# Kernel tuning notes

Measured on AMD Instinct MI355X. Metric: run time of the kernel, lower is better.

## Reference

```python
import math
import jax, jax.numpy as jnp
from jax import lax
import numpy as np

D_MODEL = 2048
BATCH = 1
SEQ = 8192
DEPTH = 2
DEC_BATCH = 16
DEC_SEQ = 2048

PLE_DIM = 256
GRID_W = 64
QBLK = 128
N_BRANCH = 4
H_A = 4
DK_A = 64
DV_A = 128
H_B = 4
Q_RANK_B = 512
KV_RANK_B = 512
DN_B = 128
DR_B = 64
DV_B = 128
H_C = 4
KV_C = 2
DH_C = 128
H_D = 4
DH_D = 128
DILATIONS = ((128, 1), (512, 4), (2048, 16))
N_DIL = 3
BRANCH_W = 512
D_FF = 4 * D_MODEL
N_BUCKETS = 32
REL_MAX_DIST = 1024
N_BIAS_HEADS = H_A + N_DIL * H_D
ROPE_THETA = 10000.0
NORM_EPS = 1e-6
NEG_INF = -1e30
IN_SIZES = (H_A * 2 * DK_A, H_A * 2 * DK_A, H_A * DV_A,
            Q_RANK_B, KV_RANK_B, DR_B,
            H_C * DH_C, KV_C * DH_C, KV_C * DH_C,
            N_DIL * H_D * DH_D, H_D * DH_D, H_D * DH_D)
IN_SPLITS = tuple(int(s) for s in np.cumsum(IN_SIZES)[:-1])
IN_WIDTH = int(sum(IN_SIZES))


def rms_norm(x, g):
    xf = x.astype(jnp.float32)
    y = xf * lax.rsqrt(jnp.mean(xf * xf, axis=-1, keepdims=True) + NORM_EPS)
    return (y * g).astype(x.dtype)


def rel_bucket(rel):
    half = N_BUCKETS // 2
    exact = half // 2
    n = jnp.abs(rel)
    nf = jnp.maximum(n, 1).astype(jnp.float32)
    large = exact + (jnp.log(nf / exact) / math.log(REL_MAX_DIST / exact) * (half - exact)).astype(jnp.int32)
    large = jnp.minimum(large, half - 1)
    return jnp.where(rel > 0, half, 0) + jnp.where(n < exact, n, large)


def rope(x, pos):
    d = x.shape[-1]
    half = d // 2
    inv = jnp.power(ROPE_THETA, -2.0 * jnp.arange(half, dtype=jnp.float32) / d)
    ang = pos[:, None] * inv[None, :]
    cos = jnp.cos(ang)[:, None, :]
    sin = jnp.sin(ang)[:, None, :]
    x1 = x[..., :half].astype(jnp.float32)
    x2 = x[..., half:].astype(jnp.float32)
    return jnp.concatenate([x1 * cos - x2 * sin, x2 * cos + x1 * sin], axis=-1).astype(x.dtype)


def axial_rope(x, row, col):
    half = x.shape[-1] // 2
    return jnp.concatenate([rope(x[..., :half], row), rope(x[..., half:], col)], axis=-1)


def dense_attention(q, k, v, bias_tbl, scale):
    B, S, Hk, G, dk = q.shape
    T = k.shape[1]
    nb = S // QBLK
    qb = q.reshape(B, nb, QBLK, Hk, G, dk).transpose(1, 0, 2, 3, 4, 5)
    kpos = jnp.arange(T, dtype=jnp.int32)

    def one(args):
        qblk, idx = args
        s = jnp.einsum('bqhgd,bkhd->bhgqk', qblk, k, preferred_element_type=jnp.float32) * scale
        if bias_tbl is not None:
            qpos = idx * QBLK + jnp.arange(QBLK, dtype=jnp.int32)
            bucket = rel_bucket(kpos[None, :] - qpos[:, None])
            s = s + bias_tbl[bucket].transpose(2, 3, 0, 1)
        p = jax.nn.softmax(s, axis=-1)
        return jnp.einsum('bhgqk,bkhd->bqhgd', p.astype(v.dtype), v)

    o = lax.map(one, (qb, jnp.arange(nb, dtype=jnp.int32)))
    return o.transpose(1, 0, 2, 3, 4, 5).reshape(B, S, Hk, G, v.shape[-1])


def dilated_band_attention(q, k, v, window, dil, bias_tbl, scale):
    B, S, H, d = q.shape
    half = window // (2 * dil)
    L = S // dil
    nb = -(-L // half)
    Lp = nb * half

    def to_sub(x):
        return x.reshape(B, L, dil, H, x.shape[-1]).transpose(0, 2, 1, 3, 4)

    qs = jnp.pad(to_sub(q), ((0, 0), (0, 0), (0, Lp - L), (0, 0), (0, 0))).reshape(B, dil, nb, half, H, d)

    def key_blocks(x):
        xp = jnp.pad(to_sub(x), ((0, 0), (0, 0), (half, Lp - L + half), (0, 0), (0, 0)))
        xb = xp.reshape(B, dil, nb + 2, half, H, x.shape[-1])
        return jnp.concatenate([xb[:, :, :-2], xb[:, :, 1:-1], xb[:, :, 2:]], axis=3)

    kb = key_blocks(k)
    vb = key_blocks(v)
    s = jnp.einsum('brnqhd,brnkhd->brnhqk', qs, kb, preferred_element_type=jnp.float32) * scale
    qi = jnp.arange(half, dtype=jnp.int32)[:, None]
    kj = jnp.arange(3 * half, dtype=jnp.int32)[None, :]
    rel = kj - half - qi
    bias = bias_tbl[rel_bucket(rel * dil)].transpose(2, 0, 1)
    kpos = (jnp.arange(nb, dtype=jnp.int32)[:, None] - 1) * half + kj
    valid = (kpos >= 0) & (kpos < L)
    mask = (jnp.abs(rel) <= half)[None] & valid[:, None, :]
    s = jnp.where(mask[:, None], s + bias, NEG_INF)
    lse = jax.nn.logsumexp(s, axis=-1)
    p = jnp.exp(s - lse[..., None])
    o = jnp.einsum('brnhqk,brnkhd->brnqhd', p.astype(v.dtype), vb)
    o = o.reshape(B, dil, Lp, H, d)[:, :, :L].transpose(0, 2, 1, 3, 4).reshape(B, S, H, d)
    lse = lse.transpose(0, 1, 2, 4, 3).reshape(B, dil, Lp, H)[:, :, :L].transpose(0, 2, 1, 3).reshape(B, S, H)
    return o, lse


def diff_attention(aq, ak, av, q_g, k_g, lq1, lk1, lq2, lk2, out_g, bias_tbl, lam_init):
    B, S, _ = aq.shape
    q = rms_norm(aq.reshape(B, S, H_A, 2, DK_A), q_g)
    k = rms_norm(ak.reshape(B, S, H_A, 2, DK_A), k_g)
    v = av.reshape(B, S, H_A, DV_A)
    tbl = bias_tbl[:, :, None]
    o1 = dense_attention(q[:, :, :, 0, None], k[:, :, :, 0], v, tbl, DK_A ** -0.5)
    o2 = dense_attention(q[:, :, :, 1, None], k[:, :, :, 1], v, tbl, DK_A ** -0.5)
    lam = (jnp.exp(jnp.sum(lq1.astype(jnp.float32) * lk1.astype(jnp.float32)))
           - jnp.exp(jnp.sum(lq2.astype(jnp.float32) * lk2.astype(jnp.float32))) + lam_init)
    o = (o1 - lam.astype(o1.dtype) * o2)[:, :, :, 0]
    o = rms_norm(o, out_g) * (1.0 - lam_init)
    return o.reshape(B, S, H_A * DV_A)


def latent_attention(cq, ckv, kr, cq_g, ckv_g, w_uq, w_ukv, q_g, k_g, pos):
    B, S, _ = cq.shape
    q = (rms_norm(cq, cq_g) @ w_uq).reshape(B, S, H_B, DN_B + DR_B)
    kv = (rms_norm(ckv, ckv_g) @ w_ukv).reshape(B, S, H_B, DN_B + DV_B)
    k_nope = kv[..., :DN_B]
    v = kv[..., DN_B:]
    k = jnp.concatenate([k_nope, jnp.broadcast_to(kr[:, :, None, :], (B, S, H_B, DR_B))], axis=-1)
    q = rms_norm(q, q_g)
    k = rms_norm(k, k_g)
    q = jnp.concatenate([q[..., :DN_B], rope(q[..., DN_B:], pos)], axis=-1)
    k = jnp.concatenate([k[..., :DN_B], rope(k[..., DN_B:], pos)], axis=-1)
    o = dense_attention(q[:, :, :, None], k, v, None, (DN_B + DR_B) ** -0.5)
    return o.reshape(B, S, H_B * DV_B)


def axial_gqa(cq, ck, cv, q_g, k_g, row, col):
    B, S, _ = cq.shape
    q = axial_rope(rms_norm(cq.reshape(B, S, H_C, DH_C), q_g), row, col)
    k = axial_rope(rms_norm(ck.reshape(B, S, KV_C, DH_C), k_g), row, col)
    v = cv.reshape(B, S, KV_C, DH_C)
    o = dense_attention(q.reshape(B, S, KV_C, H_C // KV_C, DH_C), k, v, None, DH_C ** -0.5)
    return o.reshape(B, S, H_C * DH_C)


def dilated_mixture(dq, dk, dv, q_g, k_g, bias_tbl):
    B, S, _ = dq.shape
    q = rms_norm(dq.reshape(B, S, N_DIL, H_D, DH_D), q_g)
    k = rms_norm(dk.reshape(B, S, H_D, DH_D), k_g)
    v = dv.reshape(B, S, H_D, DH_D)
    outs = []
    lses = []
    for g, (window, dil) in enumerate(DILATIONS):
        o, l = dilated_band_attention(q[:, :, g], k, v, window, dil,
                                      bias_tbl[:, g * H_D:(g + 1) * H_D], DH_D ** -0.5)
        outs.append(o)
        lses.append(l)
    w = jax.nn.softmax(jnp.stack(lses), axis=0)
    o = jnp.einsum('gbsh,gbshd->bshd', w.astype(v.dtype), jnp.stack(outs))
    return o.reshape(B, S, H_D * DH_D)


def setup_inputs(seed: int = 0) -> dict:
    key = jax.random.key(seed)
    ks = iter(jax.random.split(key, 40))
    f32 = jnp.float32

    def nrm(shape, scale):
        return jax.random.normal(next(ks), shape, f32) * scale

    def gain(shape):
        return 1.0 + 0.1 * jax.random.normal(next(ks), shape, f32)

    return {
        'x_prompt': nrm((BATCH, SEQ, D_MODEL), 1.0),
        'x_sample': nrm((DEC_BATCH, DEC_SEQ, D_MODEL), 1.0),
        'p_prompt': nrm((DEPTH, BATCH, SEQ, PLE_DIM), 1.0),
        'p_sample': nrm((DEPTH, DEC_BATCH, DEC_SEQ, PLE_DIM), 1.0),
        'rel_bias': nrm((N_BUCKETS, N_BIAS_HEADS), 0.5),
        'norm_mix': gain((DEPTH, D_MODEL)),
        'w_in': nrm((DEPTH, D_MODEL, IN_WIDTH), D_MODEL ** -0.5),
        'a_q_norm': gain((DEPTH, DK_A)),
        'a_k_norm': gain((DEPTH, DK_A)),
        'a_lambda_q1': nrm((DEPTH, DK_A), 0.1),
        'a_lambda_k1': nrm((DEPTH, DK_A), 0.1),
        'a_lambda_q2': nrm((DEPTH, DK_A), 0.1),
        'a_lambda_k2': nrm((DEPTH, DK_A), 0.1),
        'a_out_norm': gain((DEPTH, DV_A)),
        'b_cq_norm': gain((DEPTH, Q_RANK_B)),
        'b_ckv_norm': gain((DEPTH, KV_RANK_B)),
        'b_w_uq': nrm((DEPTH, Q_RANK_B, H_B * (DN_B + DR_B)), Q_RANK_B ** -0.5),
        'b_w_ukv': nrm((DEPTH, KV_RANK_B, H_B * (DN_B + DV_B)), KV_RANK_B ** -0.5),
        'b_q_norm': gain((DEPTH, DN_B + DR_B)),
        'b_k_norm': gain((DEPTH, DN_B + DR_B)),
        'c_q_norm': gain((DEPTH, DH_C)),
        'c_k_norm': gain((DEPTH, DH_C)),
        'd_q_norm': gain((DEPTH, DH_D)),
        'd_k_norm': gain((DEPTH, DH_D)),
        'w_gate': nrm((DEPTH, N_BRANCH, D_MODEL, D_MODEL), D_MODEL ** -0.5),
        'w_branch': nrm((DEPTH, N_BRANCH, BRANCH_W, D_MODEL), BRANCH_W ** -0.5),
        'w_out': nrm((DEPTH, D_MODEL, D_MODEL), D_MODEL ** -0.5),
        'norm_ffn': gain((DEPTH, D_MODEL)),
        'w_ff1': nrm((DEPTH, D_MODEL, D_FF), D_MODEL ** -0.5),
        'w_ff2': nrm((DEPTH, D_FF, D_MODEL), D_FF ** -0.5),
        'norm_ple': gain((DEPTH, D_MODEL)),
        'w_ple_gate': nrm((DEPTH, D_MODEL, D_MODEL), D_MODEL ** -0.5),
        'w_ple_proj': nrm((DEPTH, PLE_DIM, D_MODEL), PLE_DIM ** -0.5),
    }


def reference(x_prompt, x_sample, p_prompt, p_sample, rel_bias, norm_mix, w_in,
# ... rest of the reference not shown
```

## Files before the change

### kernel.hip

```cpp
#include <hip/hip_runtime.h>
#include <hip/hip_cooperative_groups.h>
#include <cstdio>
#include <cstdint>
namespace cg = cooperative_groups;

#ifndef COOP
#define COOP 1
#endif
#ifndef ATTN_V2
#define ATTN_V2 1
#endif

#define LAS __attribute__((address_space(3)))
typedef unsigned short bf16_t;
typedef short bf16x8 __attribute__((ext_vector_type(8)));
typedef float f32x4 __attribute__((ext_vector_type(4)));
typedef float f32x16 __attribute__((ext_vector_type(16)));
typedef unsigned u32x4 __attribute__((ext_vector_type(4)));
typedef unsigned u32x2 __attribute__((ext_vector_type(2)));
typedef float f32x4u __attribute__((ext_vector_type(4), aligned(4)));

constexpr int DM = 2048, TALL = 40960, TP = 8192, SS = 2048;
constexpr int NP = 5120;
constexpr int TCM = 24576;
constexpr int NVT = 1280;
constexpr int DFF = 8192;
constexpr int PC_AQ = 0, PC_AK = 512, PC_BCQ = 1024, PC_BCKV = 1536, PC_CQ = 2048, PC_CK = 2560, PC_DQ = 2816, PC_DK = 4352, PC_BKR = 4864;
constexpr float LOG2E = 1.4426950408889634f;
constexpr float EPS = 1e-6f;
constexpr int TABA_N = 16384, TABA_OFF = 8192, TABD_N = 2304, TABD_OFF = 1152;

constexpr size_t MiB = 1u << 20;
constexpr size_t WS_CTL = 0;
constexpr size_t WS_TABA = 64 * 1024;
constexpr size_t WS_TABD = 384 * 1024;
constexpr size_t WS_W = 1 * MiB;
constexpr size_t WO_IN = 0;
constexpr size_t WO_INV = WO_IN + (size_t)NP * 2048 * 2;
constexpr size_t WO_G = WO_INV + (size_t)NVT * 2048 * 2;
constexpr size_t WO_B = WO_G + (size_t)8192 * 2048 * 2;
constexpr size_t WO_O = WO_B + (size_t)8192 * 512 * 2;
constexpr size_t WO_1 = WO_O + (size_t)2048 * 2048 * 2;
constexpr size_t WO_2 = WO_1 + (size_t)8192 * 2048 * 2;
constexpr size_t WO_PG = WO_2 + (size_t)2048 * 8192 * 2;
constexpr size_t WO_PP = WO_PG + (size_t)2048 * 2048 * 2;
constexpr size_t WO_UQ = WO_PP + (size_t)2048 * 256 * 2;
constexpr size_t WO_UKN = WO_UQ + (size_t)768 * 512 * 2;
constexpr size_t WO_UKV = WO_UKN + (size_t)512 * 512 * 2;
constexpr size_t WO_END = WO_UKV + (size_t)512 * 512 * 2;
static_assert(WO_END <= 148 * MiB, "weights");
constexpr size_t WS_H = WS_W + 148 * MiB;
constexpr size_t WS_R1 = WS_H + (size_t)TCM * 2048 * 2;
constexpr size_t R1_PROJ = 0;
constexpr size_t R1_VT = R1_PROJ + (size_t)TCM * NP * 2;
constexpr size_t R1_QB = R1_VT + (size_t)NVT * TCM * 2;
constexpr size_t R1_KB = R1_QB + (size_t)TCM * 768 * 2;
constexpr size_t R1_VTB = R1_KB + (size_t)TCM * 768 * 2;
constexpr size_t R1_END = R1_VTB + (size_t)512 * TCM * 2;
static_assert(R1_END >= (size_t)TCM * 8192 * 2, "Y / FFH overlay");
constexpr size_t WS_R2 = WS_R1 + R1_END;
constexpr size_t WS_R3 = WS_R2 + (size_t)TCM * 2048 * 4;
constexpr size_t WS_END = WS_R3 + (size_t)TCM * 2048 * 2;

constexpr int LDS_BYTES = 147456;

__device__ __forceinline__ unsigned cvt_pk_bf16(float lo, float hi) { unsigned r; asm volatile("v_cvt_pk_bf16_f32 %0, %1, %2" : "=v"(r) : "v"(lo), "v"(hi)); return r; }
__device__ __forceinline__ float bf_lo(unsigned u) { return __uint_as_float(u << 16); }
__device__ __forceinline__ float bf_hi(unsigned u) { return __uint_as_float(u & 0xffff0000u); }
__device__ __forceinline__ float wave_sum(float v) {
#pragma unroll
    for (int o = 1; o < 64; o <<= 1) v += __shfl_xor(v, o);
    return v;
}
__device__ __forceinline__ float sigmoidf_fast(float x) { return __builtin_amdgcn_rcpf(1.0f + __builtin_amdgcn_exp2f(-x * LOG2E)); }
__device__ __forceinline__ const float* xrow_ptr(const float* s0, const float* s1, int m) { return m < TP ? s0 + (size_t)m * DM : s1 + (size_t)(m - TP) * DM; }

namespace pg8 {
constexpr int BM = 256, BK = 64, HALF = 128, HTB = HALF * BK * 2, STAGE_BYTES = 8 * HTB, NXCD = 8, WGM = 8;
__host__ __device__ __forceinline__ int lds_byte(int r, int c) { const int st = (r >> 4) * 2 + (c >> 5), rr = r & 15, cc = c & 31, ob = rr * 64 + cc * 2; return st * 1024 + (ob ^ (((ob >> 9) & 1) << 5)); }
__host__ __device__ __forceinline__ void stage_rc(int b, int& R, int& C) { const int st = b / 1024, sb = b % 1024, swz = sb ^ (((sb >> 9) & 1) << 5); R = (st >> 1) * 16 + swz / 64; C = (st & 1) * 32 + (swz % 64) / 2; }
__host__ __device__ __forceinline__ int perm32(int rho) { const int n = rho >> 4, i = rho & 15; return 8 * (i >> 2) + 4 * n + (i & 3); }

struct Unit { int pm, pn; long aoff; };
struct Gemm { const bf16_t* A; const bf16_t* Bt; int lda, ldb, K; };

struct Order {
    int nM, nN, nwg, G, c, rep, adiv; long astep;
    __device__ void init(int nM_, int nN_, int G_, int c_, int rep_, int adiv_, long astep_) { nM = nM_; nN = nN_; nwg = nM * nN; G = G_; c = c_; rep = rep_; adiv = adiv_; astep = astep_; }
    __device__ bool next(int i, Unit& u) const {
        const int t = i / rep, sub = i - t * rep;
        const long L = (long)t * G + c; if (L >= nwg) return false;
        int wgid = (int)L; { const int q = nwg / NXCD, r = nwg % NXCD, xcd = wgid % NXCD, off = wgid / NXCD; wgid = (xcd < r ? xcd * (q + 1) : r * (q + 1) + (xcd - r) * q) + off; }
        const int nig = WGM * nN, gid = wgid / nig, fm = gid * WGM, gsz = (nM - fm) < WGM ? (nM - fm) : WGM;
        u.pm = fm + ((wgid % nig) % gsz); const int pn = (wgid % nig) / gsz; u.pn = pn + sub * nN; u.aoff = (long)(pn / adiv) * astep; return true;
    }
};

enum { EK_BF16 = 0, EK_SPLIT192 = 1, EK_RELU2 = 2, EK_GATE = 3, EK_RES = 4, EK_PLE = 5 };
struct Epi {
    static constexpr bool PERM = true;
    int kind; bf16_t* O; long ldc; const bf16_t* Y; float* part; const float* xs0; const float* xs1; float* xout; int m0;
    __device__ __forceinline__ void operator()(const f32x4 (&acc)[2][2][4][2], const Unit& u, int wr, int wc, int fr, int fq) const {
        const int row0 = u.pm * BM + wr * 64 + fr, col0 = u.pn * BM + wc * 32 + 8 * fq;
        if (kind <= EK_RELU2) {
#pragma unroll
            for (int ai = 0; ai < 2; ++ai)
#pragma unroll
                for (int m = 0; m < 4; ++m) { const int row = row0 + ai * HALF + m * 16;
#pragma unroll
                    for (int bj = 0; bj < 2; ++bj) { int col = col0 + bj * HALF; f32x4 v0 = acc[ai][bj][m][0], v1 = acc[ai][bj][m][1];
                        if (kind == EK_RELU2) {
#pragma unroll
                            for (int e = 0; e < 4; ++e) { float a = fmaxf(v0[e], 0.f), b = fmaxf(v1[e], 0.f); v0[e] = a * a; v1[e] = b * b; } }
                        if (kind == EK_SPLIT192) col = (col >> 7) * 192 + (col & 127);
                        u32x4 w; w.x = cvt_pk_bf16(v0[0], v0[1]); w.y = cvt_pk_bf16(v0[2], v0[3]); w.z = cvt_pk_bf16(v1[0], v1[1]); w.w = cvt_pk_bf16(v1[2], v1[3]);
                        *(u32x4*)(O + (size_t)row * ldc + col) = w; } }
        } else if (kind == EK_GATE) {
            const int oc = u.pn * 64 + wc * 16 + 4 * fq;
#pragma unroll
            for (int ai = 0; ai < 2; ++ai)
#pragma unroll
                for (int m = 0; m < 4; ++m) { const int row = row0 + ai * HALF + m * 16;
                    const bf16_t* yp = Y + (size_t)row * 8192 + oc;
                    f32x4 r = (f32x4){0.f, 0.f, 0.f, 0.f};
#pragma unroll
                    for (int b = 0; b < 4; ++b) { const u32x2 y = *(const u32x2*)(yp + b * 2048); const f32x4 v = acc[ai][b >> 1][m][b & 1];
                        r[0] += sigmoidf_fast(v[0]) * bf_lo(y.x); r[1] += sigmoidf_fast(v[1]) * bf_hi(y.x); r[2] += sigmoidf_fast(v[2]) * bf_lo(y.y); r[3] += sigmoidf_fast(v[3]) * bf_hi(y.y); }
                    u32x2 w; w.x = cvt_pk_bf16(r[0], r[1]); w.y = cvt_pk_bf16(r[2], r[3]);
                    *(u32x2*)(O + (size_t)row * 2048 + oc) = w; }
        } else {
#pragma unroll
            for (int ai = 0; ai < 2; ++ai)
#pragma unroll
                for (int m = 0; m < 4; ++m) { const int row = row0 + ai * HALF + m * 16; const int gm = m0 + row;
                    const float* xs = xrow_ptr(xs0, xs1, gm); float* xo = xout + (size_t)gm * DM;
#pragma unroll
                    for (int bj = 0; bj < 2; ++bj) { const int col = col0 + bj * HALF; f32x4 v0 = acc[ai][bj][m][0], v1 = acc[ai][bj][m][1];
                        const f32x4 x0 = *(const f32x4*)(xs + col), x1 = *(const f32x4*)(xs + col + 4);
                        if (kind == EK_PLE) { const u32x4 y = *(const u32x4*)(Y + (size_t)row * 2048 + col);
                            v0[0] = sigmoidf_fast(v0[0]) * bf_lo(y.x); v0[1] = sigmoidf_fast(v0[1]) * bf_hi(y.x); v0[2] = sigmoidf_fast(v0[2]) * bf_lo(y.y); v0[3] = sigmoidf_fast(v0[3]) * bf_hi(y.y);
                            v1[0] = sigmoidf_fast(v1[0]) * bf_lo(y.z); v1[1] = sigmoidf_fast(v1[1]) * bf_hi(y.z); v1[2] = sigmoidf_fast(v1[2]) * bf_lo(y.w); v1[3] = sigmoidf_fast(v1[3]) * bf_hi(y.w); }
                        *(f32x4*)(xo + col) = x0 + v0; *(f32x4*)(xo + col + 4) = x1 + v1; } }
        }
    }
};

template <bool ALIGN_EPI = true>
__device__ __forceinline__ void gemm_phase(LAS unsigned char* lds, const Gemm g, const Order& S, const Epi& E, const int tid) {
    const int wid = __builtin_amdgcn_readfirstlane(tid >> 6), lane = tid & 63, wr = wid >> 2, wc = wid & 3, fr = lane & 15, fq = lane >> 4;
    const int K = g.K, nt = K / BK;
    unsigned voffA[2], voffB[2];
#pragma unroll
    for (int i = 0; i < 2; ++i) { int R, C; stage_rc(tid * 16 + i * 8192, R, C); const int Rb = Epi::PERM ? ((R & ~31) + perm32(R & 31)) : R;
        voffA[i] = (unsigned)(R * g.lda + C) * 2u; voffB[i] = (unsigned)(Rb * g.ldb + C) * 2u; }
    const size_t kstep = (size_t)(BK * 2);
    const size_t hstA = (size_t)HALF * g.lda * 2, hstB = (size_t)HALF * g.ldb * 2;
    const size_t tstA = 2 * hstA, tstB = 2 * hstB;
    const unsigned ldsw = (unsigned)wid * 1024u;
    const int aoff = lds_byte(wr * 64 + fr, fq * 8), boff = lds_byte(wc * 32 + fr, fq * 8);
#define PG8_SA(b, h) (((b) * 2 + (h)) * HTB)
#define PG8_SB(b, h) ((4 + (b) * 2 + (h)) * HTB)
#define PG8_STAGE(bufoff, gbase, voff) do { _Pragma("unroll") for (int _i = 0; _i < 2; ++_i) \
        __builtin_amdgcn_global_load_lds((const unsigned*)((const char*)(gbase) + (voff)[_i]), (LAS unsigned*)(lds + (bufoff) + ldsw + _i * 8192), 16, 0, 0); } while (0)
#define PG8_LDA(dst, b, h) do { _Pragma("unroll") for (int m = 0; m < 4; ++m) _Pragma("unroll") for (int k = 0; k < 2; ++k) dst[m][k] = *(const LAS bf16x8*)(lds + PG8_SA(b, h) + aoff + m * 2048 + k * 1024); } while (0)
#define PG8_LDB(dst, b, h) do { _Pragma("unroll") for (int n = 0; n < 2; ++n) _Pragma("unroll") for (int k = 0; k < 2; ++k) dst[n][k] = *(const LAS bf16x8*)(lds + PG8_SB(b, h) + boff + n * 2048 + k * 1024); } while (0)
#define PG8_MMA(ai, bj, At, Bt) do { __builtin_amdgcn_s_setprio(1); _Pragma("unroll") for (int m = 0; m < 4; ++m) _Pragma("unroll") for (int n = 0; n < 2; ++n) _Pragma("unroll") for (int k = 0; k < 2; ++k) \
        acc[ai][bj][m][n] = __builtin_amdgcn_mfma_f32_16x16x32_bf16(Bt[n][k], At[m][k], acc[ai][bj][m][n], 0, 0, 0); __builtin_amdgcn_s_setprio(0); } while (0)
#define PG8_WAIT_V(n) asm volatile("s_waitcnt vmcnt(" #n ")" ::: "memory")
#define PG8_WAIT_L(n) asm volatile("s_waitcnt lgkmcnt(" #n ")" ::: "memory")
#define PG8_BAR __builtin_amdgcn_s_barrier()
#define PG8_SCHED __builtin_amdgcn_sched_barrier(0)
    Unit cur, nxt; int ui = 0;
    if (!S.next(0, cur)) return;
    f32x4 acc[2][2][4][2];
#pragma unroll
    for (int a = 0; a < 2; ++a)
#pragma unroll
        for (int b = 0; b < 2; ++b)
#pragma unroll
            for (int m = 0; m < 4; ++m)
#pragma unroll
                for (int n = 0; n < 2; ++n) acc[a][b][m][n] = (f32x4){0.f, 0.f, 0.f, 0.f};
    bf16x8 At[4][2], B0[2][2], B1[2][2];
    const char* cA = (const char*)g.A + (size_t)cur.pm * tstA + cur.aoff; const char* cB = (const char*)g.Bt + (size_t)cur.pn * tstB;
    PG8_STAGE(PG8_SB(0, 0), cB, voffB); PG8_STAGE(PG8_SB(0, 1), cB + hstB, voffB); PG8_STAGE(PG8_SA(0, 0), cA, voffA); PG8_STAGE(PG8_SA(0, 1), cA + hstA, voffA);
    if (wr == 1) PG8_BAR;
    PG8_WAIT_V(2); PG8_BAR;
    PG8_STAGE(PG8_SB(1, 0), cB + kstep, voffB); PG8_STAGE(PG8_SA(1, 0), cA + kstep, voffA); PG8_STAGE(PG8_SB(1, 1), cB + hstB + kstep, voffB);
    PG8_WAIT_V(6); PG8_BAR;
    for (;;) {
        const bool has_next = S.next(ui + 1, nxt);
        const char* nA = has_next ? (const char*)g.A + (size_t)nxt.pm * tstA + nxt.aoff : cA; const char* nB = has_next ? (const char*)g.Bt + (size_t)nxt.pn * tstB : cB;
        for (int t = 0; t < nt; t += 2) {
            const bool last = (t == nt - 2);
            const char* a1 = cA + (size_t)(t + 1) * kstep;
            const char* a2 = last ? nA : cA + (size_t)(t + 2) * kstep; const char* b2 = last ? nB : cB + (size_t)(t + 2) * kstep;
            const char* a3 = a2 + kstep; const char* b3 = b2 + kstep;
            PG8_LDB(B0, 0, 0); PG8_LDB(B1, 0, 1); PG8_SCHED; PG8_LDA(At, 0, 0); PG8_STAGE(PG8_SA(1, 1), a1 + hstA, voffA);
            PG8_WAIT_V(8); PG8_WAIT_L(0); PG8_BAR; PG8_MMA(0, 0, At, B0); PG8_MMA(0, 1, At, B1); PG8_BAR; PG8_SCHED;
            PG8_LDA(At, 0, 1); PG8_STAGE(PG8_SB(0, 0), b2, voffB); PG8_STAGE(PG8_SB(0, 1), b2 + hstB, voffB); PG8_STAGE(PG8_SA(0, 0), a2, voffA);
            PG8_WAIT_V(8); PG8_WAIT_L(0); PG8_BAR; PG8_MMA(1, 0, At, B0); PG8_MMA(1, 1, At, B1); PG8_BAR; PG8_SCHED;
            PG8_LDB(B0, 1, 0); PG8_LDB(B1, 1, 1); PG8_SCHED; PG8_LDA(At, 1, 0); PG8_STAGE(PG8_SA(0, 1), a2 + hstA, voffA);
            PG8_WAIT_V(8); PG8_WAIT_L(0); PG8_BAR; PG8_MMA(0, 0, At, B0); PG8_MMA(0, 1, At, B1); PG8_BAR; PG8_SCHED;
            PG8_LDA(At, 1, 1); PG8_STAGE(PG8_SB(1, 0), b3, voffB); PG8_STAGE(PG8_SB(1, 1), b3 + hstB, voffB); PG8_STAGE(PG8_SA(1, 0), a3, voffA);
            PG8_WAIT_V(8); PG8_WAIT_L(0); PG8_BAR; PG8_MMA(1, 0, At, B0); PG8_MMA(1, 1, At, B1); PG8_BAR; PG8_SCHED;
        }
        if constexpr (ALIGN_EPI) { if (wr == 0) PG8_BAR; }
        E(acc, cur, wr, wc, fr, fq);
        if (!has_next) break;
#pragma unroll
        for (int a = 0; a < 2; ++a)
#pragma unroll
            for (int b = 0; b < 2; ++b)
#pragma unroll
                for (int m = 0; m < 4; ++m)
#pragma unroll
                    for (int n = 0; n < 2; ++n) acc[a][b][m][n] = (f32x4){0.f, 0.f, 0.f, 0.f};
        cur = nxt; cA = nA; cB = nB; ++ui;
        if constexpr (ALIGN_EPI) { if (wr == 1) PG8_BAR; }
// ... 199 lines not shown
        if (k0 + 32 < kend) { const bf16_t* knp = kp + (long)(k0 + 32) * ldk;
#pragma unroll
            for (int s = 0; s < NS; ++s) kf[s] = *(const bf16x8*)(knp + 16 * s); }
        if (TAB) {
#pragma unroll
            for (int r = 0; r < 16; ++r) sc[r] += tb[r >> 2][r & 3]; }
        float mx = sc[0];
#pragma unroll
        for (int r = 1; r < 16; ++r) mx = fmaxf(mx, sc[r]);
        mx = fmaxf(mx, __shfl_xor(mx, 32));
        const float mn = fmaxf(st.m, mx);
        const float alpha = __builtin_amdgcn_exp2f(st.m - mn);
        st.m = mn;
        float ps = 0.f;
#pragma unroll
        for (int r = 0; r < 16; ++r) { sc[r] = __builtin_amdgcn_exp2f(sc[r] - mn); ps += sc[r]; }
        st.l = st.l * alpha + ps;
#pragma unroll
        for (int d = 0; d < 4; ++d)
#pragma unroll
            for (int r = 0; r < 16; ++r) st.o[d][r] *= alpha;
        u32x4 p0, p1;
        p0.x = cvt_pk_bf16(sc[0], sc[1]); p0.y = cvt_pk_bf16(sc[2], sc[3]); p0.z = cvt_pk_bf16(sc[4], sc[5]); p0.w = cvt_pk_bf16(sc[6], sc[7]);
        p1.x = cvt_pk_bf16(sc[8], sc[9]); p1.y = cvt_pk_bf16(sc[10], sc[11]); p1.z = cvt_pk_bf16(sc[12], sc[13]); p1.w = cvt_pk_bf16(sc[14], sc[15]);
        const bf16x8 pf0 = __builtin_bit_cast(bf16x8, p0), pf1 = __builtin_bit_cast(bf16x8, p1);
#pragma unroll
        for (int d = 0; d < 4; ++d) { st.o[d] = __builtin_amdgcn_mfma_f32_32x32x16_bf16(vf[d][0], pf0, st.o[d], 0, 0, 0); st.o[d] = __builtin_amdgcn_mfma_f32_32x32x16_bf16(vf[d][1], pf1, st.o[d], 0, 0, 0); }
    }
}
__device__ __forceinline__ void astate_finish(AState& st) {
    const float l = st.l + __shfl_xor(st.l, 32); const float inv = 1.0f / l;
#pragma unroll
    for (int d = 0; d < 4; ++d)
#pragma unroll
        for (int r = 0; r < 16; ++r) st.o[d][r] *= inv;
}
__device__ __forceinline__ void store_o(const f32x16 (&o)[4], bf16_t* op) {
#pragma unroll
    for (int d = 0; d < 4; ++d)
#pragma unroll
        for (int g = 0; g < 4; ++g) { u32x2 w; w.x = cvt_pk_bf16(o[d][4 * g], o[d][4 * g + 1]); w.y = cvt_pk_bf16(o[d][4 * g + 2], o[d][4 * g + 3]); *(u32x2*)(op + 32 * d + 8 * g) = w; }
}
__device__ __forceinline__ int pi32(int n) { return (n & ~12) | ((n & 4) << 1) | ((n & 8) >> 1); }

struct AttnBufs { const bf16_t* PROJ; const bf16_t* VT; const bf16_t* QB; const bf16_t* KB; const bf16_t* VTB; bf16_t* BR; const float* tabA; const float* tabD; };

__device__ __forceinline__ void attn_unit(const Args& a, const AttnBufs& B, int layer, int mixer, int head, int row0  , int S, int q0  , int lane, LAS float* stash) {
#define ATT_LANE_SETUP int ln_ = lane; asm volatile("" : "+v"(ln_)); const int n = ln_ & 31, hi = ln_ >> 5, pr = pi32(n); const long qrow = (long)row0 + q0 + n; bf16_t* op = B.BR + qrow * 2048 + 4 * hi;
#ifdef ONLY_MIXER
    mixer = ONLY_MIXER;
#endif
    if (mixer == 0) {
        ATT_LANE_SETUP
        const float lam_init = layer == 0 ? 0.2f : 0.35550906759f;
        const float d1 = wave_sum(a.in[I_ALQ1][layer * 64 + lane] * a.in[I_ALK1][layer * 64 + lane]);
        const float d2 = wave_sum(a.in[I_ALQ2][layer * 64 + lane] * a.in[I_ALK2][layer * 64 + lane]);
        const float lam = expf(d1) - expf(d2) + lam_init;
        const bf16_t* vp = B.VT + (long)(head * 128 + n) * TCM + row0 + 8 * hi;
        const float* tp = B.tabA + head * TABA_N + TABA_OFF - (q0 + n) + 8 * hi;
        { AState st; astate_init(st);
          attn_pass<64, true>(st, B.PROJ + qrow * NP + PC_AQ + head * 128 + 8 * hi, B.PROJ + (long)(row0 + pr) * NP + PC_AK + head * 128 + 8 * hi, NP, vp, TCM, 0, S, tp);
          astate_finish(st);
#pragma unroll
          for (int d = 0; d < 4; ++d)
#pragma unroll
              for (int r = 0; r < 16; ++r) stash[(d * 16 + r) * 64 + lane] = st.o[d][r]; }
        AState st; astate_init(st);
        attn_pass<64, true>(st, B.PROJ + qrow * NP + PC_AQ + head * 128 + 64 + 8 * hi, B.PROJ + (long)(row0 + pr) * NP + PC_AK + head * 128 + 64 + 8 * hi, NP, vp, TCM, 0, S, tp);
        astate_finish(st);
        float ss = 0.f;
#pragma unroll
        for (int d = 0; d < 4; ++d)
#pragma unroll
            for (int r = 0; r < 16; ++r) { const float v = stash[(d * 16 + r) * 64 + lane] - lam * st.o[d][r]; st.o[d][r] = v; ss += v * v; }
        ss += __shfl_xor(ss, 32);
        const float rs = (1.0f - lam_init) / sqrtf(ss * (1.0f / 128.0f) + EPS);
        const float* gn = a.in[I_AON] + layer * 128 + 4 * hi;
#pragma unroll
        for (int d = 0; d < 4; ++d)
#pragma unroll
            for (int g = 0; g < 4; ++g) { const f32x4 gg = *(const f32x4*)(gn + 32 * d + 8 * g);
#pragma unroll
                for (int e = 0; e < 4; ++e) st.o[d][4 * g + e] *= rs * gg[e]; }
        store_o(st.o, op + head * 128);
    } else if (mixer == 1) {
        ATT_LANE_SETUP
        AState st; astate_init(st);
        attn_pass<192, false, true>(st, B.QB + qrow * 768 + head * 192 + 8 * hi, B.KB + (long)(row0 + pr) * 768 + head * 192 + 8 * hi, 768,
                              B.VTB + (long)(head * 128 + n) * TCM + row0 + 8 * hi, TCM, 0, S, nullptr, (LAS bf16x8*)stash + lane);
        astate_finish(st); store_o(st.o, op + 512 + head * 128);
    } else if (mixer == 2) {
        ATT_LANE_SETUP
        const int kv = head >> 1;
        AState st; astate_init(st);
        attn_pass<128, false>(st, B.PROJ + qrow * NP + PC_CQ + head * 128 + 8 * hi, B.PROJ + (long)(row0 + pr) * NP + PC_CK + kv * 128 + 8 * hi, NP,
                              B.VT + (long)(512 + kv * 128 + n) * TCM + row0 + 8 * hi, TCM, 0, S, nullptr);
        astate_finish(st); store_o(st.o, op + 1024 + head * 128);
    } else {
        ATT_LANE_SETUP
        AState st; astate_init(st);
        const bf16_t* kp = B.PROJ + (long)(row0 + pr) * NP + PC_DK + head * 128 + 8 * hi;
        const bf16_t* vp = B.VT + (long)(768 + head * 128 + n) * TCM + row0 + 8 * hi;
#pragma unroll 1
        for (int g = 0; g < 3; ++g) { const int W = g == 0 ? 64 : (g == 1 ? 256 : 1024);
            const int kb = q0 - W > 0 ? q0 - W : 0, ke = q0 + 32 + W < S ? q0 + 32 + W : S;
            attn_pass<128, true>(st, B.PROJ + qrow * NP + PC_DQ + (g * 4 + head) * 128 + 8 * hi, kp, NP, vp, TCM, kb, ke, B.tabD + (g * 4 + head) * TABD_N + TABD_OFF - (q0 + n) + 8 * hi); }
        astate_finish(st); store_o(st.o, op + 1536 + head * 128);
    }
}
__device__ __forceinline__ void attn_phase(const Args& a, const AttnBufs& B, int layer, int chunk, unsigned* ctr, int lane, LAS float* stash) {
    const int npr = chunk == 0 ? 1 : 0, nsm = chunk == 0 ? 4 : 12, TC = chunk == 0 ? 16384 : 24576;
    const int nP = npr * 1024, nS = nsm * 256, nD = TC / 8, total = 3 * nP + 3 * nS + nD;
    for (;;) {
        unsigned uu = 0; if (lane == 0) uu = atomicAdd(ctr, 1u);
        int u = __builtin_amdgcn_readfirstlane((int)uu);
        if (u >= total) break;
        int mixer, head, row0, S, q0;
        if (u < 3 * nP) { mixer = u / nP; const int r = u % nP; q0 = (r % 256) * 32; head = r / 256; row0 = 0; S = TP; }
        else { u -= 3 * nP;
            if (u < 3 * nS) { mixer = u / nS; const int r = u % nS; q0 = (r % 64) * 32; head = (r / 64) % 4; row0 = npr * TP + (r / 256) * SS; S = SS; }
            else { u -= 3 * nS; mixer = 3; const int qb = u % (TC / 32); head = u / (TC / 32); const int q = qb * 32;
                if (npr && q < TP) { row0 = 0; S = TP; } else { row0 = npr * TP + ((q - npr * TP) / SS) * SS; S = SS; }
                q0 = q - row0; } }
#ifdef ONLY_MIXER
        if (mixer != ONLY_MIXER) continue;
#endif
        attn_unit(a, B, layer, mixer, head, row0, S, q0, lane, stash);
    }
}


constexpr int A2_RSV = 144, A2_BUFSZ = 64 * 400 + 128 * A2_RSV;
static_assert(2 * A2_BUFSZ <= 131072 && 2 * A2_BUFSZ >= 65536, "attention LDS");
template <int DKL, int DK, bool TAB>
__device__ __forceinline__ void attn2_pass(AState& st, LAS unsigned char* buf, const bf16_t* qp, int koff, const bf16_t* Kg, long ldk, const bf16_t* Vg, long ldv,
                                           int kbeg, int kend, const float* tp, int wlo, int whi, int tid_in, int lane) {
    constexpr int NS = DK / 16, PR = DKL / 8, NKP = DKL / 64, RSK = DKL * 2 + 16, KBYTES = 64 * RSK;
    int tid = tid_in; asm volatile("" : "+v"(tid));
    const int n = lane & 31, hi = lane >> 5, pr = pi32(n);
    bf16x8 qf[NS];
#pragma unroll
    for (int s = 0; s < NS; ++s) qf[s] = *(const bf16x8*)(qp + 16 * s);
    u32x4 kreg[NKP], vreg[2];
    int krow[NKP], kc[NKP];
#pragma unroll
    for (int i = 0; i < NKP; ++i) { const int p = tid + 512 * i; krow[i] = p / PR; kc[i] = p % PR; }
#define A2_GLOAD(k0_) do { _Pragma("unroll") for (int i = 0; i < NKP; ++i) kreg[i] = *(const u32x4*)(Kg + (long)((k0_) + krow[i]) * ldk + 8 * kc[i]); \
        _Pragma("unroll") for (int i = 0; i < 2; ++i) { const int p = tid + 512 * i; vreg[i] = *(const u32x4*)(Vg + (long)(p >> 3) * ldv + (k0_) + 8 * (p & 7)); } } while (0)
#define A2_LSTORE(b_) do { _Pragma("unroll") for (int i = 0; i < NKP; ++i) *(LAS u32x4*)(buf + (b_) * A2_BUFSZ + krow[i] * RSK + kc[i] * 16) = kreg[i]; \
        _Pragma("unroll") for (int i = 0; i < 2; ++i) { const int p = tid + 512 * i; *(LAS u32x4*)(buf + (b_) * A2_BUFSZ + KBYTES + (p >> 3) * A2_RSV + (p & 7) * 16) = vreg[i]; } } while (0)
    A2_GLOAD(kbeg); A2_LSTORE(0); __syncthreads();
    int b = 0;
    const int kfo = pr * RSK + koff + hi * 16, vfo = KBYTES + n * A2_RSV + hi * 16;
    for (int k0 = kbeg; k0 < kend; k0 += 64) {
        const bool more = k0 + 64 < kend;
        if (more) A2_GLOAD(k0 + 64);
        LAS unsigned char* bb = buf + b * A2_BUFSZ;
#pragma unroll
        for (int sb = 0; sb < 2; ++sb) {
            const int ks = k0 + 32 * sb;
            if (ks + 32 <= wlo || ks >= whi) continue;
            f32x4 tb[4];
            if (TAB) {
#pragma unroll
                for (int s = 0; s < 2; ++s) { tb[2 * s] = *(const f32x4u*)(tp + ks + 16 * s); tb[2 * s + 1] = *(const f32x4u*)(tp + ks + 16 * s + 4); } }
            f32x16 sc;
#pragma unroll
            for (int r = 0; r < 16; ++r) sc[r] = 0.f;
#pragma unroll
            for (int s = 0; s < NS; ++s) { const bf16x8 kf = *(const LAS bf16x8*)(bb + kfo + (32 * sb) * RSK + 32 * s); sc = __builtin_amdgcn_mfma_f32_32x32x16_bf16(kf, qf[s], sc, 0, 0, 0); }
            if (TAB) {
#pragma unroll
                for (int r = 0; r < 16; ++r) sc[r] += tb[r >> 2][r & 3]; }
            float mx = sc[0];
#pragma unroll
            for (int r = 1; r < 16; ++r) mx = fmaxf(mx, sc[r]);
            mx = fmaxf(mx, __shfl_xor(mx, 32));
            if (__any(mx > st.m + 8.0f)) {
                const float mn = fmaxf(st.m, mx); const float alpha = __builtin_amdgcn_exp2f(st.m - mn); st.m = mn; st.l *= alpha;
#pragma unroll
                for (int d = 0; d < 4; ++d)
#pragma unroll
                    for (int r = 0; r < 16; ++r) st.o[d][r] *= alpha;
            }
            float ps = 0.f;
#pragma unroll
            for (int r = 0; r < 16; ++r) { sc[r] = __builtin_amdgcn_exp2f(sc[r] - st.m); ps += sc[r]; }
            st.l += ps;
            u32x4 p0, p1;
            p0.x = cvt_pk_bf16(sc[0], sc[1]); p0.y = cvt_pk_bf16(sc[2], sc[3]); p0.z = cvt_pk_bf16(sc[4], sc[5]); p0.w = cvt_pk_bf16(sc[6], sc[7]);
            p1.x = cvt_pk_bf16(sc[8], sc[9]); p1.y = cvt_pk_bf16(sc[10], sc[11]); p1.z = cvt_pk_bf16(sc[12], sc[13]); p1.w = cvt_pk_bf16(sc[14], sc[15]);
            const bf16x8 pf0 = __builtin_bit_cast(bf16x8, p0), pf1 = __builtin_bit_cast(bf16x8, p1);
#pragma unroll
            for (int d = 0; d < 4; ++d) {
                const bf16x8 v0 = *(const LAS bf16x8*)(bb + vfo + (32 * d) * A2_RSV + 64 * sb), v1 = *(const LAS bf16x8*)(bb + vfo + (32 * d) * A2_RSV + 64 * sb + 32);
                st.o[d] = __builtin_amdgcn_mfma_f32_32x32x16_bf16(v0, pf0, st.o[d], 0, 0, 0); st.o[d] = __builtin_amdgcn_mfma_f32_32x32x16_bf16(v1, pf1, st.o[d], 0, 0, 0); }
        }
        if (more) A2_LSTORE(b ^ 1);
        __syncthreads();
        b ^= 1;
    }
#undef A2_GLOAD
#undef A2_LSTORE
}

__device__ __forceinline__ void attn2_unit(const Args& a, const AttnBufs& B, int layer, int mixer, int head, int row0, int S, int q0, int tid, int lane, int wave, LAS unsigned char* buf) {
#ifdef ONLY_MIXER2
    mixer = ONLY_MIXER2;
#endif
    if (mixer == 0) {
        int ln_ = lane; asm volatile("" : "+v"(ln_)); const int n = ln_ & 31, hi = ln_ >> 5;
        const int half = wave >> 2, qw = q0 + 32 * (wave & 3); const long qrow = (long)row0 + qw + n;
        const float lam_init = layer == 0 ? 0.2f : 0.35550906759f;
        AState st; astate_init(st);
        attn2_pass<128, 64, true>(st, buf, B.PROJ + qrow * NP + PC_AQ + head * 128 + 64 * half + 8 * hi, 128 * half, B.PROJ + (long)row0 * NP + PC_AK + head * 128, NP,
                                  B.VT + (long)(head * 128) * TCM + row0, TCM, 0, S, B.tabA + head * TABA_N + TABA_OFF - (qw + n) + 8 * hi, 0, S, tid, ln_);
        astate_finish(st);
        LAS float* xb = (LAS float*)buf + (wave & 3) * 4096;
        if (half == 1) {
#pragma unroll
            for (int d = 0; d < 4; ++d)
#pragma unroll
                for (int r = 0; r < 16; ++r) xb[(d * 16 + r) * 64 + ln_] = st.o[d][r]; }
        __syncthreads();
        if (half == 0) {
            const float d1 = wave_sum(a.in[I_ALQ1][layer * 64 + ln_] * a.in[I_ALK1][layer * 64 + ln_]);
            const float d2 = wave_sum(a.in[I_ALQ2][layer * 64 + ln_] * a.in[I_ALK2][layer * 64 + ln_]);
            const float lam = expf(d1) - expf(d2) + lam_init;
            float ss = 0.f;
#pragma unroll
            for (int d = 0; d < 4; ++d)
#pragma unroll
                for (int r = 0; r < 16; ++r) { const float v = st.o[d][r] - lam * xb[(d * 16 + r) * 64 + ln_]; st.o[d][r] = v; ss += v * v; }
            ss += __shfl_xor(ss, 32);
            const float rs = (1.0f - lam_init) / sqrtf(ss * (1.0f / 128.0f) + EPS);
            const float* gn = a.in[I_AON] + layer * 128 + 4 * hi;
#pragma unroll
            for (int d = 0; d < 4; ++d)
#pragma unroll
                for (int g = 0; g < 4; ++g) { const f32x4 gg = *(const f32x4*)(gn + 32 * d + 8 * g);
#pragma unroll
                    for (int e = 0; e < 4; ++e) st.o[d][4 * g + e] *= rs * gg[e]; }
            store_o(st.o, B.BR + qrow * 2048 + 4 * hi + head * 128);
        }
    } else if (mixer == 1) {
        int ln_ = lane; asm volatile("" : "+v"(ln_)); const int n = ln_ & 31, hi = ln_ >> 5;
        const int qw = q0 + 32 * wave; const long qrow = (long)row0 + qw + n;
        AState st; astate_init(st);
        attn2_pass<192, 192, false>(st, buf, B.QB + qrow * 768 + head * 192 + 8 * hi, 0, B.KB + (long)row0 * 768 + head * 192, 768,
                                    B.VTB + (long)(head * 128) * TCM + row0, TCM, 0, S, nullptr, 0, S, tid, ln_);
        astate_finish(st); store_o(st.o, B.BR + qrow * 2048 + 4 * hi + 512 + head * 128);
    } else if (mixer == 2) {
        int ln_ = lane; asm volatile("" : "+v"(ln_)); const int n = ln_ & 31, hi = ln_ >> 5;
        const int qw = q0 + 32 * wave; const long qrow = (long)row0 + qw + n; const int kv = head >> 1;
        AState st; astate_init(st);
        attn2_pass<128, 128, false>(st, buf, B.PROJ + qrow * NP + PC_CQ + head * 128 + 8 * hi, 0, B.PROJ + (long)row0 * NP + PC_CK + kv * 128, NP,
                                    B.VT + (long)(512 + kv * 128) * TCM + row0, TCM, 0, S, nullptr, 0, S, tid, ln_);
        astate_finish(st); store_o(st.o, B.BR + qrow * 2048 + 4 * hi + 1024 + head * 128);
    } else {
        int ln_ = lane; asm volatile("" : "+v"(ln_)); const int n = ln_ & 31, hi = ln_ >> 5;
        const int qw = q0 + 32 * wave; const long qrow = (long)row0 + qw + n;
        AState st; astate_init(st);
#pragma unroll 1
        for (int g = 0; g < 3; ++g) { const int W = g == 0 ? 64 : (g == 1 ? 256 : 1024);
            const int kb = q0 - W > 0 ? q0 - W : 0, ke = q0 + 256 + W < S ? q0 + 256 + W : S;
            attn2_pass<128, 128, true>(st, buf, B.PROJ + qrow * NP + PC_DQ + (g * 4 + head) * 128 + 8 * hi, 0, B.PROJ + (long)row0 * NP + PC_DK + head * 128, NP,
                                       B.VT + (long)(768 + head * 128) * TCM + row0, TCM, kb, ke, B.tabD + (g * 4 + head) * TABD_N + TABD_OFF - (qw + n) + 8 * hi, qw - W, qw + 32 + W, tid, ln_); }
        astate_finish(st); store_o(st.o, B.BR + qrow * 2048 + 4 * hi + 1536 + head * 128);
    }
}
__device__ __forceinline__ void attn2_phase(const Args& a, const AttnBufs& B, int layer, int chunk, unsigned* ctr, int tid, int lane, int wave, LAS unsigned char* lds) {
    const int npr = chunk == 0 ? 1 : 0, nsm = chunk == 0 ? 4 : 12, TC = chunk == 0 ? 16384 : 24576;
    const int c0 = npr * 128, c1 = npr * 128, c2 = npr * 256, c3 = TC / 64, c4 = nsm * 32, c5 = nsm * 32, c6 = nsm * 64;
    const int total = c0 + c1 + c2 + c3 + c4 + c5 + c6;
    volatile LAS int* uw = (volatile LAS int*)(lds + 131072);
    for (;;) {
        __syncthreads();
        if (tid == 0) *uw = (int)atomicAdd(ctr, 1u);
        __syncthreads();
        int u = __builtin_amdgcn_readfirstlane(*uw);
        if (u >= total) break;
        int mixer, head, row0, S, q0;
        if (u < c0 + c1 + c2) { row0 = 0; S = TP;
            if (u < c0) { mixer = 1; q0 = (u % 32) * 256; head = u / 32; }
            else if (u < c0 + c1) { u -= c0; mixer = 2; q0 = (u % 32) * 256; head = u / 32; }
            else { u -= c0 + c1; mixer = 0; q0 = (u % 64) * 128; head = u / 64; }
        } else { u -= c0 + c1 + c2;
            if (u < c3) { mixer = 3; const int nb = TC / 256; const int q = (u % nb) * 256; head = u / nb;
                if (npr && q < TP) { row0 = 0; S = TP; } else { row0 = npr * TP + ((q - npr * TP) / SS) * SS; S = SS; }
                q0 = q - row0; }
            else { u -= c3; S = SS;
                if (u < c4) { mixer = 1; q0 = (u % 8) * 256; head = (u / 8) % 4; row0 = npr * TP + (u / 32) * SS; }
                else if (u < c4 + c5) { u -= c4; mixer = 2; q0 = (u % 8) * 256; head = (u / 8) % 4; row0 = npr * TP + (u / 32) * SS; }
                else { u -= c4 + c5; mixer = 0; q0 = (u % 16) * 128; head = (u / 16) % 4; row0 = npr * TP + (u / 64) * SS; } } }
        attn2_unit(a, B, layer, mixer, head, row0, S, q0, tid, lane, wave, lds);
    }
}


#define XB_TMO      128
#define XB_XCNT(j)  (256  + 64 * (j))
#define XB_XSUB(j)  (1280 + 64 * (j))
#define XB_XGEN(j)  (2304 + 64 * (j))
#define XB_TOP      3328
#define XB_TOPGEN   3392
#define XCD_BAR_WORDS 3456
#define XB_SPIN_CAP (1u << 22)
__device__ __forceinline__ unsigned xb_ld(unsigned* p)              { return __hip_atomic_load(p, __ATOMIC_RELAXED, __HIP_MEMORY_SCOPE_AGENT); }
__device__ __forceinline__ unsigned xb_add(unsigned* p, unsigned v) { return __hip_atomic_fetch_add(p, v, __ATOMIC_RELAXED, __HIP_MEMORY_SCOPE_AGENT); }
__device__ __forceinline__ unsigned xb_xcc_id() { return (unsigned)__builtin_amdgcn_s_getreg((3 << 11) | 20) & 0xFu; }
#define XB_SPIN(cond, bar) do { unsigned _sp = 0; while (cond) { __builtin_amdgcn_s_sleep(1); \
    if ((++_sp & 255u) == 0u) { if (xb_ld(&(bar)[XB_TMO])) break; if (_sp > XB_SPIN_CAP) { atomicAdd(&(bar)[XB_TMO], 1u); break; } } } } while (0)
struct XcdBarrier { unsigned* bar; unsigned x; volatile LAS unsigned* st; };
__device__ __forceinline__ XcdBarrier xcd_barrier_post(unsigned* bar, volatile LAS unsigned* st) {
    XcdBarrier b; b.bar = bar; b.x = xb_xcc_id(); b.st = st;
    if (threadIdx.x == 0) (void)xb_add(&bar[XB_XCNT(b.x)], 1u);
    return b;
}
__device__ __forceinline__ void xcd_barrier_complete(unsigned* bar, unsigned x, unsigned& nloc, unsigned& nx) {
    const unsigned G = gridDim.x * gridDim.y * gridDim.z;
    unsigned sum, cnt, mine, sp = 0u;
    for (;;) {
        sum = 0u; cnt = 0u; mine = 0u;
#pragma unroll
        for (unsigned j = 0; j < 16; ++j) { const unsigned c = xb_ld(&bar[XB_XCNT(j)]); sum += c; cnt += (c > 0u) ? 1u : 0u; mine = (j == x) ? c : mine; }
        if (sum == G) break;
        __builtin_amdgcn_s_sleep(1);
        if ((++sp & 255u) == 0u) { if (xb_ld(&bar[XB_TMO])) break; if (sp > XB_SPIN_CAP) { atomicAdd(&bar[XB_TMO], 1u); break; } }
    }
    nloc = mine > 0u ? mine : 1u; nx = cnt > 0u ? cnt : 1u;
}
__device__ __forceinline__ void xcd_barrier(const XcdBarrier& b) {
    asm volatile("s_waitcnt vmcnt(0)" ::: "memory");
    __syncthreads();
    if (threadIdx.x == 0) {
        unsigned* bar = b.bar;
        __builtin_amdgcn_s_waitcnt(0);
        unsigned nloc = b.st[0], nx = b.st[1];
        if (nloc == 0u) { xcd_barrier_complete(bar, b.x, nloc, nx); b.st[0] = nloc; b.st[1] = nx; }
        const unsigned old = xb_add(&bar[XB_XSUB(b.x)], 1u);
        const unsigned gen = old / nloc;
        if (old + 1u == (gen + 1u) * nloc) {
            __builtin_amdgcn_fence(__ATOMIC_RELEASE, "agent");
            asm volatile("s_waitcnt vmcnt(0)" ::: "memory");
            const unsigned og = xb_add(&bar[XB_TOP], 1u);
            const unsigned tg = og / nx;
            if (og + 1u == (tg + 1u) * nx) xb_add(&bar[XB_TOPGEN], 1u);
            else XB_SPIN(xb_ld(&bar[XB_TOPGEN]) == tg, bar);
            __builtin_amdgcn_fence(__ATOMIC_ACQUIRE, "agent");
// ... 135 lines not shown
```

Baseline: 16.85 ms.

## Interleave softmax exp with MFMAs across 64-key tile in attention inner loop

Processes both 32-key halves of each 64-key tile together. The exp/sum/convert work for one half is interleaved with the QK and PV MFMAs of the other half using sched_barrier hints. The exponentials now use the running max from before the tile (mref), and the rescale check is deferred until after the PV accumulation. The running max is seeded from the first key block so the initial reference is reasonable. This also drops the per-32 window skip in favour of a coarser per-64 check, and replaces the inline-asm bf16 pack with a compiler vector conversion. The risk is overflow or precision loss when scores exceed the stale max by up to 8 in log2 units, plus wasted work on partially masked tiles.

```diff
diff --git a/kernel.hip b/kernel.hip
--- a/kernel.hip
+++ b/kernel.hip
@@ -64,7 +64,8 @@
 
 constexpr int LDS_BYTES = 147456;
 
-__device__ __forceinline__ unsigned cvt_pk_bf16(float lo, float hi) { unsigned r; asm volatile("v_cvt_pk_bf16_f32 %0, %1, %2" : "=v"(r) : "v"(lo), "v"(hi)); return r; }
+typedef float f32x2_t __attribute__((ext_vector_type(2))); typedef __bf16 bf16x2_t __attribute__((ext_vector_type(2)));
+__device__ __forceinline__ unsigned cvt_pk_bf16(float lo, float hi) { f32x2_t v = {lo, hi}; bf16x2_t b = __builtin_convertvector(v, bf16x2_t); return __builtin_bit_cast(unsigned, b); }
 __device__ __forceinline__ float bf_lo(unsigned u) { return __uint_as_float(u << 16); }
 __device__ __forceinline__ float bf_hi(unsigned u) { return __uint_as_float(u & 0xffff0000u); }
 __device__ __forceinline__ float wave_sum(float v) {
@@ -570,29 +571,73 @@
     A2_GLOAD(kbeg); A2_LSTORE(0); __syncthreads();
     int b = 0;
     const int kfo = pr * RSK + koff + hi * 16, vfo = KBYTES + n * A2_RSV + hi * 16;
+    if (st.m < -1.0e38f) {
+        f32x16 sc;
+#pragma unroll
+        for (int r = 0; r < 16; ++r) sc[r] = 0.f;
+#pragma unroll
+        for (int s = 0; s < NS; ++s) { const bf16x8 kf0 = *(const LAS bf16x8*)(buf + kfo + 32 * s); sc = __builtin_amdgcn_mfma_f32_32x32x16_bf16(kf0, qf[s], sc, 0, 0, 0); }
+        float mx = sc[0];
+#pragma unroll
+        for (int r = 1; r < 16; ++r) mx = fmaxf(mx, sc[r]);
+        mx = fmaxf(mx, __shfl_xor(mx, 32));
+        st.m = fmaxf(mx, -60.0f);
+    }
     for (int k0 = kbeg; k0 < kend; k0 += 64) {
         const bool more = k0 + 64 < kend;
         if (more) A2_GLOAD(k0 + 64);
         LAS unsigned char* bb = buf + b * A2_BUFSZ;
-#pragma unroll
-        for (int sb = 0; sb < 2; ++sb) {
-            const int ks = k0 + 32 * sb;
-            if (ks + 32 <= wlo || ks >= whi) continue;
-            f32x4 tb[4];
+        if (!(k0 + 64 <= wlo || k0 >= whi)) {
+#define A2_SB() __builtin_amdgcn_sched_barrier(0x0124)
+            f32x4 tb[8];
             if (TAB) {
 #pragma unroll
-                for (int s = 0; s < 2; ++s) { tb[2 * s] = *(const f32x4u*)(tp + ks + 16 * s); tb[2 * s + 1] = *(const f32x4u*)(tp + ks + 16 * s + 4); } }
-            f32x16 sc;
-#pragma unroll
-            for (int r = 0; r < 16; ++r) sc[r] = 0.f;
-#pragma unroll
-            for (int s = 0; s < NS; ++s) { const bf16x8 kf = *(const LAS bf16x8*)(bb + kfo + (32 * sb) * RSK + 32 * s); sc = __builtin_amdgcn_mfma_f32_32x32x16_bf16(kf, qf[s], sc, 0, 0, 0); }
-            if (TAB) {
-#pragma unroll
-                for (int r = 0; r < 16; ++r) sc[r] += tb[r >> 2][r & 3]; }
-            float mx = sc[0];
-#pragma unroll
-            for (int r = 1; r < 16; ++r) mx = fmaxf(mx, sc[r]);
+                for (int s = 0; s < 4; ++s) { tb[2 * s] = *(const f32x4u*)(tp + k0 + 16 * s); tb[2 * s + 1] = *(const f32x4u*)(tp + k0 + 16 * s + 4); } }
+            f32x16 sc0, sc1;
+#pragma unroll
+            for (int r = 0; r < 16; ++r) { sc0[r] = 0.f; sc1[r] = 0.f; }
+            u32x4 pw[4];
+            float mx = -3.0e38f, ps = 0.f;
+            const float mref = st.m;
+#pragma unroll
+            for (int s = 0; s < NS; ++s) { const bf16x8 kf0 = *(const LAS bf16x8*)(bb + kfo + 32 * s); sc0 = __builtin_amdgcn_mfma_f32_32x32x16_bf16(kf0, qf[s], sc0, 0, 0, 0); }
+            A2_SB();
+#pragma unroll
+            for (int s = 0; s < NS; ++s) {
+                const bf16x8 kf1 = *(const LAS bf16x8*)(bb + kfo + 32 * RSK + 32 * s);
+                sc1 = __builtin_amdgcn_mfma_f32_32x32x16_bf16(kf1, qf[s], sc1, 0, 0, 0);
+                A2_SB();
+#pragma unroll
+                for (int pp = (8 * s) / NS; pp < (8 * (s + 1)) / NS; ++pp) {
+                    float x0 = sc0[2 * pp], x1 = sc0[2 * pp + 1];
+                    if (TAB) { x0 += tb[(2 * pp) >> 2][(2 * pp) & 3]; x1 += tb[(2 * pp + 1) >> 2][(2 * pp + 1) & 3]; }
+                    mx = fmaxf(mx, fmaxf(x0, x1));
+                    const float e0 = __builtin_amdgcn_exp2f(x0 - mref), e1 = __builtin_amdgcn_exp2f(x1 - mref);
+                    ps += e0 + e1; pw[pp >> 2][pp & 3] = cvt_pk_bf16(e0, e1); }
+                A2_SB();
+            }
+            {
+                const bf16x8 pf0 = __builtin_bit_cast(bf16x8, pw[0]), pf1 = __builtin_bit_cast(bf16x8, pw[1]);
+#pragma unroll
+                for (int i = 0; i < 8; ++i) { const int h = i >> 2, d = i & 3;
+                    const bf16x8 v = *(const LAS bf16x8*)(bb + vfo + (32 * d) * A2_RSV + 32 * h);
+                    st.o[d] = __builtin_amdgcn_mfma_f32_32x32x16_bf16(v, h ? pf1 : pf0, st.o[d], 0, 0, 0);
+                    A2_SB();
+                    { const int pp = i; float x0 = sc1[2 * pp], x1 = sc1[2 * pp + 1];
+                      if (TAB) { x0 += tb[4 + ((2 * pp) >> 2)][(2 * pp) & 3]; x1 += tb[4 + ((2 * pp + 1) >> 2)][(2 * pp + 1) & 3]; }
+                      mx = fmaxf(mx, fmaxf(x0, x1));
+                      const float e0 = __builtin_amdgcn_exp2f(x0 - mref), e1 = __builtin_amdgcn_exp2f(x1 - mref);
+                      ps += e0 + e1; pw[2 + (pp >> 2)][pp & 3] = cvt_pk_bf16(e0, e1); }
+                    A2_SB(); }
+            }
+            {
+                const bf16x8 pf2 = __builtin_bit_cast(bf16x8, pw[2]), pf3 = __builtin_bit_cast(bf16x8, pw[3]);
+#pragma unroll
+                for (int i = 0; i < 8; ++i) { const int h = i >> 2, d = i & 3;
+                    const bf16x8 v = *(const LAS bf16x8*)(bb + vfo + (32 * d) * A2_RSV + 64 + 32 * h);
+                    st.o[d] = __builtin_amdgcn_mfma_f32_32x32x16_bf16(v, h ? pf3 : pf2, st.o[d], 0, 0, 0); }
+            }
+            st.l += ps;
             mx = fmaxf(mx, __shfl_xor(mx, 32));
             if (__any(mx > st.m + 8.0f)) {
                 const float mn = fmaxf(st.m, mx); const float alpha = __builtin_amdgcn_exp2f(st.m - mn); st.m = mn; st.l *= alpha;
@@ -601,18 +646,7 @@
 #pragma unroll
                     for (int r = 0; r < 16; ++r) st.o[d][r] *= alpha;
             }
-            float ps = 0.f;
-#pragma unroll
-            for (int r = 0; r < 16; ++r) { sc[r] = __builtin_amdgcn_exp2f(sc[r] - st.m); ps += sc[r]; }
-            st.l += ps;
-            u32x4 p0, p1;
-            p0.x = cvt_pk_bf16(sc[0], sc[1]); p0.y = cvt_pk_bf16(sc[2], sc[3]); p0.z = cvt_pk_bf16(sc[4], sc[5]); p0.w = cvt_pk_bf16(sc[6], sc[7]);
-            p1.x = cvt_pk_bf16(sc[8], sc[9]); p1.y = cvt_pk_bf16(sc[10], sc[11]); p1.z = cvt_pk_bf16(sc[12], sc[13]); p1.w = cvt_pk_bf16(sc[14], sc[15]);
-            const bf16x8 pf0 = __builtin_bit_cast(bf16x8, p0), pf1 = __builtin_bit_cast(bf16x8, p1);
-#pragma unroll
-            for (int d = 0; d < 4; ++d) {
-                const bf16x8 v0 = *(const LAS bf16x8*)(bb + vfo + (32 * d) * A2_RSV + 64 * sb), v1 = *(const LAS bf16x8*)(bb + vfo + (32 * d) * A2_RSV + 64 * sb + 32);
-                st.o[d] = __builtin_amdgcn_mfma_f32_32x32x16_bf16(v0, pf0, st.o[d], 0, 0, 0); st.o[d] = __builtin_amdgcn_mfma_f32_32x32x16_bf16(v1, pf1, st.o[d], 0, 0, 0); }
+#undef A2_SB
         }
         if (more) A2_LSTORE(b ^ 1);
         __syncthreads();
```

Result: no change. 16.71 ms (-0.9%).
